# Performance work log

Measured on AMD Instinct MI355X. Metric: run time of the kernel, lower is better.

The kernel has to match this reference:

```python
"""Hybrid interleaved backbone for a flow-matching / diffusion generator over latent tokens.

Inputs:
  x     (BATCH, SEQ, D_MODEL)     noisy latent tokens on a GRID_W-wide grid (row = t // GRID_W, col = t % GRID_W)
  c     (BATCH, D_MODEL)          per-sample conditioning vector (timestep + pooled condition)
  ctx   (BATCH, CTX_LEN, D_MODEL) context tokens, an un-noised prefix sharing the trunk weights
  c_ctx (D_MODEL,)                learned constant conditioning vector for context tokens
  plus all per-layer parameters.
Output:
  (BATCH, SEQ, D_MODEL) final-RMSNormed latent stream.

Layer i uses mixer (i mod 2): 0 = multi-head latent attention (low-rank KV, decoupled 2-D axial rotary key),
1 = grouped Fourier token mixing (real part of 2-D DFT over (positions, group channels)). Each mixer branch carries
a SiLU gate path from the same input projection (Mamba-block style) and replaces the channel mixer.
"""
import math
import jax, jax.numpy as jnp
from jax import lax

D_MODEL = 1024
BATCH = 4
SEQ = 8192
DEPTH = 4

GRID_W = 64
CTX_LEN = 256
N_MIXERS = 2
NORM_EPS = 1e-6

MLA_HEADS = 8
QK_NOPE = 128
QK_ROPE = 64
V_DIM = 128
Q_LORA = 256
KV_LORA = 128
MLA_WIDTH = MLA_HEADS * V_DIM
MLA_IN_WIDTH = Q_LORA + KV_LORA + QK_ROPE + MLA_WIDTH
ROPE_AXIS_DIM = QK_ROPE // 2
ROPE_THETA = 10000.0
Q_BLOCK = 128

FOURIER_WIDTH = D_MODEL
FOURIER_GROUPS = 8
FOURIER_GROUP_DIM = FOURIER_WIDTH // FOURIER_GROUPS

N_MLA_LAYERS = (DEPTH + 1) // 2
N_FOURIER_LAYERS = DEPTH // 2
ADA_STD = 0.5 * D_MODEL ** -0.5


def rms_norm(x, g):
    xf = x.astype(jnp.float32)
    y = xf * lax.rsqrt(jnp.mean(xf * xf, axis=-1, keepdims=True) + NORM_EPS)
    return (y * g.astype(jnp.float32)).astype(x.dtype)


def axial_rope_tables(row, col):
    inv_freq = 1.0 / (ROPE_THETA ** (jnp.arange(0, ROPE_AXIS_DIM, 2, dtype=jnp.float32) / ROPE_AXIS_DIM))
    ang_r = row.astype(jnp.float32)[:, None] * inv_freq[None, :]
    ang_c = col.astype(jnp.float32)[:, None] * inv_freq[None, :]
    return jnp.cos(ang_r), jnp.sin(ang_r), jnp.cos(ang_c), jnp.sin(ang_c)


def _rotate(t, cos, sin):
    t1, t2 = jnp.split(t, 2, axis=-1)
    return jnp.concatenate([t1 * cos - t2 * sin, t2 * cos + t1 * sin], axis=-1)


def apply_axial_rope(t, tables):
    cos_r, sin_r, cos_c, sin_c = [a.astype(t.dtype)[None, :, None, :] for a in tables]
    t_r, t_c = jnp.split(t, 2, axis=-1)
    return jnp.concatenate([_rotate(t_r, cos_r, sin_r), _rotate(t_c, cos_c, sin_c)], axis=-1)


def mla_query(c_q, g_qa, w_qup):
    b, t, _ = c_q.shape
    q = (rms_norm(c_q, g_qa) @ w_qup).reshape(b, t, MLA_HEADS, QK_NOPE + QK_ROPE)
    return q[..., :QK_NOPE], q[..., QK_NOPE:]


def mla_keyvalue(c_kv, g_kva, w_kvup):
    b, t, _ = c_kv.shape
    kv = (rms_norm(c_kv, g_kva) @ w_kvup).reshape(b, t, MLA_HEADS, QK_NOPE + V_DIM)
    return kv[..., :QK_NOPE], kv[..., QK_NOPE:]


def assemble_keys(k_nope, k_pe):
    return jnp.concatenate([k_nope, jnp.broadcast_to(k_pe, k_nope.shape[:-1] + (QK_ROPE,))], axis=-1)


def dense_attention(q, k, v):
    scale = 1.0 / math.sqrt(QK_NOPE + QK_ROPE)
    s = jnp.einsum('bqhd,bkhd->bhqk', q, k).astype(jnp.float32) * scale
    p = jax.nn.softmax(s, axis=-1).astype(v.dtype)
    return jnp.einsum('bhqk,bkhd->bqhd', p, v)


def latent_attention(q, k_lat, v_lat, k_ctx, v_ctx):
    b, t, h, dk = q.shape
    k_all = jnp.concatenate([k_ctx, k_lat], axis=1)
    v_all = jnp.concatenate([v_ctx, v_lat], axis=1)
    nb = t // Q_BLOCK
    qb = q.reshape(b, nb, Q_BLOCK, h, dk).transpose(1, 0, 2, 3, 4)
    o = lax.map(lambda qblk: dense_attention(qblk, k_all, v_all), qb)
    return o.transpose(1, 0, 2, 3, 4).reshape(b, t, h * V_DIM)


def fourier_mix(u, w_in, w_out):
    proj = u @ w_in
    z, gate = proj[..., :FOURIER_WIDTH], proj[..., FOURIER_WIDTH:]
    b, t, _ = z.shape
    zg = z.reshape(b, t, FOURIER_GROUPS, FOURIER_GROUP_DIM).astype(jnp.float32)
    y = jnp.fft.fftn(zg, axes=(1, 3), norm="ortho").real.astype(u.dtype).reshape(b, t, FOURIER_WIDTH)
    return (y * jax.nn.silu(gate)) @ w_out


def ada_params(cond_act, w, b):
    mod = cond_act @ w + b
    return jnp.split(mod, 3, axis=-1)


def setup_inputs(seed: int = 0) -> dict:
    key = jax.random.key(seed)
    ks = jax.random.split(key, 16)
    n = jax.random.normal
    f32 = jnp.float32
    return {
        "x": n(ks[0], (BATCH, SEQ, D_MODEL), f32),
        "c": n(ks[1], (BATCH, D_MODEL), f32),
        "ctx": n(ks[2], (BATCH, CTX_LEN, D_MODEL), f32),
        "c_ctx": n(ks[3], (D_MODEL,), f32),
        "norm_g": 1.0 + 0.02 * n(ks[4], (DEPTH, D_MODEL), f32),
        "w_ada": ADA_STD * n(ks[5], (DEPTH, D_MODEL, 3 * D_MODEL), f32),
        "b_ada": 0.02 * n(ks[6], (DEPTH, 3 * D_MODEL), f32),
        "mla_w_in": D_MODEL ** -0.5 * n(ks[7], (N_MLA_LAYERS, D_MODEL, MLA_IN_WIDTH), f32),
        "mla_g_qa": 1.0 + 0.02 * n(ks[8], (N_MLA_LAYERS, Q_LORA), f32),
        "mla_w_qup": Q_LORA ** -0.5 * n(ks[9], (N_MLA_LAYERS, Q_LORA, MLA_HEADS * (QK_NOPE + QK_ROPE)), f32),
        "mla_g_kva": 1.0 + 0.02 * n(ks[10], (N_MLA_LAYERS, KV_LORA), f32),
        "mla_w_kvup": KV_LORA ** -0.5 * n(ks[11], (N_MLA_LAYERS, KV_LORA, MLA_HEADS * (QK_NOPE + V_DIM)), f32),
        "mla_w_out": MLA_WIDTH ** -0.5 * n(ks[12], (N_MLA_LAYERS, MLA_WIDTH, D_MODEL), f32),
        "fno_w_in": D_MODEL ** -0.5 * n(ks[13], (N_FOURIER_LAYERS, D_MODEL, 2 * FOURIER_WIDTH), f32),
        "fno_w_out": FOURIER_WIDTH ** -0.5 * n(ks[14], (N_FOURIER_LAYERS, FOURIER_WIDTH, D_MODEL), f32),
        "final_g": 1.0 + 0.02 * n(ks[15], (D_MODEL,), f32),
    }


def reference(x, c, ctx, c_ctx, norm_g, w_ada, b_ada, mla_w_in, mla_g_qa, mla_w_qup, mla_g_kva,
              mla_w_kvup, mla_w_out, fno_w_in, fno_w_out, final_g):
    n_tok = x.shape[1]
    rows = n_tok // GRID_W
    row = jnp.repeat(jnp.arange(rows, dtype=jnp.int32), GRID_W)
    col = jnp.tile(jnp.arange(GRID_W, dtype=jnp.int32), rows)
    rope = axial_rope_tables(row, col)

    act_lat = jax.nn.silu(c)
    act_ctx = jax.nn.silu(c_ctx)
    h_lat, h_ctx = x, ctx
    kv_lo, kv_hi = Q_LORA, Q_LORA + KV_LORA
    pe_hi = kv_hi + QK_ROPE

    for i in range(DEPTH):
        mixer = i % N_MIXERS
        idx = i // N_MIXERS
        ctx_later = any(j % N_MIXERS == 0 for j in range(i + 1, DEPTH))

        sh_l, sc_l, gt_l = ada_params(act_lat, w_ada[i], b_ada[i])
        u_lat = rms_norm(h_lat, norm_g[i]) * (1.0 + sc_l[:, None, :]) + sh_l[:, None, :]
        sh_c, sc_c, gt_c = ada_params(act_ctx, w_ada[i], b_ada[i])

        if mixer == 0:
            w_in = mla_w_in[idx]
            u_ctx = rms_norm(h_ctx, norm_g[i]) * (1.0 + sc_c) + sh_c
            p_lat = u_lat @ w_in
            qn_l, qp_l = mla_query(p_lat[..., :kv_lo], mla_g_qa[idx], mla_w_qup[idx])
            kn_l, v_l = mla_keyvalue(p_lat[..., kv_lo:kv_hi], mla_g_kva[idx], mla_w_kvup[idx])
            kp_l = apply_axial_rope(p_lat[..., None, kv_hi:pe_hi], rope)
            q_l = jnp.concatenate([qn_l, apply_axial_rope(qp_l, rope)], axis=-1)
            k_l = assemble_keys(kn_l, kp_l)
            if ctx_later:
                p_ctx = u_ctx @ w_in
            else:
                p_ctx = u_ctx @ w_in[:, kv_lo:pe_hi]
                p_ctx = jnp.concatenate([jnp.zeros(p_ctx.shape[:-1] + (kv_lo,), p_ctx.dtype), p_ctx], axis=-1) if False else p_ctx
            off = 0 if not ctx_later else kv_lo
            kn_c, v_c = mla_keyvalue(p_ctx[..., off:off + KV_LORA], mla_g_kva[idx], mla_w_kvup[idx])
            k_c = assemble_keys(kn_c, p_ctx[..., None, off + KV_LORA:off + KV_LORA + QK_ROPE])

            o_lat = latent_attention(q_l, k_l, v_l, k_c, v_c)
            y_lat = (o_lat * jax.nn.silu(p_lat[..., pe_hi:])) @ mla_w_out[idx]
            if ctx_later:
                qn_c, qp_c = mla_query(p_ctx[..., :kv_lo], mla_g_qa[idx], mla_w_qup[idx])
                q_c = jnp.concatenate([qn_c, qp_c], axis=-1)
                b_, t_c = h_ctx.shape[0], h_ctx.shape[1]
                o_ctx = dense_attention(q_c, k_c, v_c).reshape(b_, t_c, MLA_WIDTH)
                y_ctx = (o_ctx * jax.nn.silu(p_ctx[..., pe_hi:])) @ mla_w_out[idx]
                h_ctx = h_ctx + gt_c * y_ctx
            h_lat = h_lat + gt_l[:, None, :] * y_lat
        else:
            y_lat = fourier_mix(u_lat, fno_w_in[idx], fno_w_out[idx])
            if ctx_later:
                u_ctx = rms_norm(h_ctx, norm_g[i]) * (1.0 + sc_c) + sh_c
                h_ctx = h_ctx + gt_c * fourier_mix(u_ctx, fno_w_in[idx], fno_w_out[idx])
            h_lat = h_lat + gt_l[:, None, :] * y_lat

    return rms_norm(h_lat, final_g)
```

## Files before the change

kernel.hip:

```cpp
#include <hip/hip_runtime.h>
#include <hip/hip_cooperative_groups.h>
#include <cstdio>
#include <cstdint>
namespace cg = cooperative_groups;

#ifndef MK_SINGLE
#define MK_SINGLE 1
#endif

#define LAS __attribute__((address_space(3)))
typedef unsigned short bf16_t;
typedef short bf16x8 __attribute__((ext_vector_type(8)));
typedef float f32x4 __attribute__((ext_vector_type(4)));
typedef float f32x16 __attribute__((ext_vector_type(16)));
typedef unsigned u32x4 __attribute__((ext_vector_type(4)));
typedef unsigned u32x2 __attribute__((ext_vector_type(2)));

constexpr int D = 1024, NB = 4, T = 8192, TC = 256, ML = NB * T, MC = NB * TC, M = ML + MC;
constexpr int H = 8, DQK = 192, DV = 128, TK = TC + T;
constexpr float EPS = 1e-6f;
constexpr float QSCALE = 0.07216878364870323f * 1.4426950408889634f;
constexpr int NPH = 22;

constexpr size_t MiB = 1u << 20;
// ... 276 lines not shown
                for (int bj = 0; bj < 2; ++bj) {
                    const int cbase = u.pn * 256 + bj * 128 + wc * 32, col8 = cbase + 8 * fq;
                    f32x4 v0 = av[bj][0], v1 = av[bj][1];
                    if (cbase < 384) { store8(CQKV + (unsigned)row * 512 + col8, v0, v1); }
                    else if (cbase < 448) {
                        store8(CQKV + (unsigned)row * 512 + col8, v0, v1);
                        const int half = (cbase - 384) >> 5;
                        if (row < ML) { const int t = row & (T - 1), pos = half ? (t & 63) : (t >> 6); rope8(v0, v1, rope + (pos * 16 + 4 * fq) * 2); }
                        int b, key; row_key(row, b, key);
                        u32x4 w; w.x = cvt_pk_bf16(v0[0], v0[1]); w.y = cvt_pk_bf16(v0[2], v0[3]); w.z = cvt_pk_bf16(v1[0], v1[1]); w.w = cvt_pk_bf16(v1[2], v1[3]);
                        bf16_t* kp = Kb + ((unsigned)(b * H) * TK + key) * DQK + 128 + half * 32 + 8 * fq;
#pragma unroll
                        for (int h = 0; h < H; ++h) *(u32x4*)(kp + (unsigned)h * TK * DQK) = w;
                    }
                    else if (cbase < 512) { unsigned z = 0u; asm volatile("" : "+v"(z)); *(u32x4*)(CQKV + (unsigned)row * 512 + col8) = (u32x4){z, z, z, z}; }
                    else {
                        f32x4 g0, g1;
#pragma unroll
                        for (int j = 0; j < 4; ++j) { g0[j] = silu_f(v0[j]); g1[j] = silu_f(v1[j]); }
                        store8(Gt + (unsigned)row * 1024 + (col8 - 512), g0, g1);
                    }
                }
            }
    }
};
struct EpiQup {
    bf16_t* Q; const float* SSQ; const float* rope;
    __device__ __forceinline__ void operator()(AccRef acc, const pg8::Unit& u, int wr, int wc, int fr, int fq) const {
        const int row0 = u.pm * 256 + wr * 64 + fr;
#pragma unroll
        for (int ai = 0; ai < 2; ++ai)
#pragma unroll
            for (int m = 0; m < 4; ++m) {
                __builtin_amdgcn_sched_barrier(0);
                const int row = row0 + ai * 128 + m * 16;
                const f32x4 sq = *(const f32x4*)(SSQ + (unsigned)row * 8);
                const float rs = QSCALE / sqrtf(((sq[0] + sq[1]) + (sq[2] + sq[3])) * (1.f / 256.f) + EPS);
#pragma unroll
                for (int bj = 0; bj < 2; ++bj) {
                    const int cbase = u.pn * 256 + bj * 128 + wc * 32;
                    f32x4 v0 = acc[ai][bj][m][0] * rs, v1 = acc[ai][bj][m][1] * rs;
                    int head, d;
                    if (cbase < 1024) { head = cbase >> 7; d = (cbase & 127) + 8 * fq; }
                    else { const int idx = (cbase - 1024) >> 5, half = idx & 1; head = idx >> 1; d = 128 + half * 32 + 8 * fq;
                        if (row < ML) { const int t = row & (T - 1), pos = half ? (t & 63) : (t >> 6); rope8(v0, v1, rope + (pos * 16 + 4 * fq) * 2); } }
                    store8(Q + ((unsigned)head * M + row) * DQK + d, v0, v1);
                }
            }
    }
};
struct EpiKVup {
    bf16_t* Kb; bf16_t* Vb; const float* SSQ;
    __device__ __forceinline__ void operator()(AccRef acc, const pg8::Unit& u, int wr, int wc, int fr, int fq) const {
        const int row0 = u.pm * 256 + wr * 64 + fr, head = u.pn;
#pragma unroll
        for (int ai = 0; ai < 2; ++ai)
#pragma unroll
            for (int m = 0; m < 4; ++m) {
                __builtin_amdgcn_sched_barrier(0);
                const int row = row0 + ai * 128 + m * 16;
                const f32x4 sq = *(const f32x4*)(SSQ + (unsigned)row * 8 + 4);
                const float rs = 1.f / sqrtf(((sq[0] + sq[1]) + (sq[2] + sq[3])) * (1.f / 128.f) + EPS);
                int b, key; row_key(row, b, key);
                const size_t kv = (unsigned)(b * H + head) * TK + key;
                store8(Kb + kv * DQK + wc * 32 + 8 * fq, acc[ai][0][m][0] * rs, acc[ai][0][m][1] * rs);
                store8(Vb + kv * DV + wc * 32 + 8 * fq, acc[ai][1][m][0] * rs, acc[ai][1][m][1] * rs);
            }
    }
};
struct EpiOut {
    const float* src_lat; const float* src_ctx; float* dst_lat; float* dst_ctx; const float* mod;
    const float* gs_next; bf16_t* Anext; float* SSQH;
    __device__ __forceinline__ void operator()(AccRef acc, const pg8::Unit& u, int wr, int wc, int fr, int fq) const {
        const int row0 = u.pm * 256 + wr * 64 + fr;
        const bool lat = u.pm * 256 < ML; const int r = lat ? (u.pm >> 5) : 4;
        const float* sb = lat ? src_lat + (unsigned)row0 * D : src_ctx + (unsigned)(row0 - ML) * D;
        float* db = lat ? dst_lat + (unsigned)row0 * D : dst_ctx + (unsigned)(row0 - ML) * D;
        const int c0 = u.pn * 256 + wc * 32 + 8 * fq;
        const float* gt = mod + r * 3072 + 2048 + c0;
        const f32x4 g00 = *(const f32x4*)(gt), g01 = *(const f32x4*)(gt + 4), g10 = *(const f32x4*)(gt + 128), g11 = *(const f32x4*)(gt + 132);
        f32x4 n00 = {1.f, 1.f, 1.f, 1.f}, n01 = n00, n10 = n00, n11 = n00;
        if (gs_next) { const float* gn = gs_next + r * 1024 + c0; n00 = *(const f32x4*)(gn); n01 = *(const f32x4*)(gn + 4); n10 = *(const f32x4*)(gn + 128); n11 = *(const f32x4*)(gn + 132); }
        f32x4 hc[4], hn[4];
        hc[0] = ld_nt4(sb + c0); hc[1] = ld_nt4(sb + c0 + 4); hc[2] = ld_nt4(sb + c0 + 128); hc[3] = ld_nt4(sb + c0 + 132);
#pragma unroll
        for (int i = 0; i < 8; ++i) {
            const int ai = i >> 2, m = i & 3, ro = (ai * 128 + m * 16) * D;
            if (i < 7) { const int rn = (((i + 1) >> 2) * 128 + ((i + 1) & 3) * 16) * D;
                hn[0] = ld_nt4(sb + rn + c0); hn[1] = ld_nt4(sb + rn + c0 + 4); hn[2] = ld_nt4(sb + rn + c0 + 128); hn[3] = ld_nt4(sb + rn + c0 + 132); }
            const f32x4 v00 = hc[0] + g00 * acc[ai][0][m][0], v01 = hc[1] + g01 * acc[ai][0][m][1], v10 = hc[2] + g10 * acc[ai][1][m][0], v11 = hc[3] + g11 * acc[ai][1][m][1];
            if (gs_next) { st_nt4(db + ro + c0, v00); st_nt4(db + ro + c0 + 4, v01); st_nt4(db + ro + c0 + 128, v10); st_nt4(db + ro + c0 + 132, v11); }
            else { *(f32x4*)(db + ro + c0) = v00; *(f32x4*)(db + ro + c0 + 4) = v01; *(f32x4*)(db + ro + c0 + 128) = v10; *(f32x4*)(db + ro + c0 + 132) = v11; }
            if (gs_next) {
                float ss = sumsq8(v00, v01) + sumsq8(v10, v11);
                const unsigned ao = (unsigned)(row0 + ai * 128 + m * 16) * 1024 + c0;
                store8(Anext + ao, v00 * n00, v01 * n01); store8(Anext + ao + 128, v10 * n10, v11 * n11);
                ss += shx(ss, 16, fr + 16 * fq); ss += shx(ss, 32, fr + 16 * fq);
                if (fq == 0) SSQH[(unsigned)(row0 + ai * 128 + m * 16) * 16 + u.pn * 4 + wc] = ss;
            }
#pragma unroll
            for (int q = 0; q < 4; ++q) hc[q] = hn[q];
        }
    }
};
struct EpiFnoIn {
    bf16_t* ZC; bf16_t* ZS; bf16_t* Gt; const float* SSQH; const float* cv;
    __device__ __forceinline__ void operator()(AccRef acc, const pg8::Unit& u, int wr, int wc, int fr, int fq) const {
        const int row0 = u.pm * 256 + wr * 64 + fr;
        float rs8[8];
#pragma unroll
        for (int i = 0; i < 4; ++i) rs8[i] = row_rstd(SSQH, row0 + i * 16);
        int rowb = row0 + 128; asm volatile("" : "+v"(rowb) : "v"(rs8[0]), "v"(rs8[1]), "v"(rs8[2]), "v"(rs8[3]));
#pragma unroll
        for (int i = 4; i < 8; ++i) rs8[i] = row_rstd(SSQH, rowb + (i & 3) * 16);
        asm volatile("" :: "v"(rs8[4]), "v"(rs8[5]), "v"(rs8[6]), "v"(rs8[7]));
        const float* cvr = cv + ((u.pm * 256 < ML) ? (u.pm >> 5) : 4) * 3072 + u.pn * 256 + wc * 32 + 8 * fq;
        const f32x4 cvq[2][2] = {{*(const f32x4*)(cvr), *(const f32x4*)(cvr + 4)}, {*(const f32x4*)(cvr + 128), *(const f32x4*)(cvr + 132)}};
#pragma unroll
        for (int ai = 0; ai < 2; ++ai)
#pragma unroll
            for (int m = 0; m < 4; ++m) {
                __builtin_amdgcn_sched_barrier(0);
                const int row = row0 + ai * 128 + m * 16;
                const float rsn = rs8[ai * 4 + m];
#pragma unroll
                for (int bj = 0; bj < 2; ++bj) {
                    const int col8 = u.pn * 256 + bj * 128 + wc * 32 + 8 * fq;
                    const f32x4 v0 = acc[ai][bj][m][0] * rsn + cvq[bj][0], v1 = acc[ai][bj][m][1] * rsn + cvq[bj][1];
                    if (u.pn < 4) store8(ZC + (unsigned)row * 1024 + col8, v0, v1);
                    else { f32x4 g0, g1;
#pragma unroll
                        for (int j = 0; j < 4; ++j) { g0[j] = silu_f(v0[j]); g1[j] = silu_f(v1[j]); }
                        store8(Gt + (unsigned)row * 1024 + (col8 - 1024), g0, g1); }
                }
            }
    }
};

__device__ __forceinline__ int rope_src(int j) { const int half = j >> 5, r = j & 31; return half * 32 + (r & 1) * 16 + (r >> 1); }
__device__ __forceinline__ int src_col(int kind, int n) {
    if (kind == 1) { if (n < 384) return n; if (n < 448) return 384 + rope_src(n - 384); if (n < 512) return -1; return n - 64; }
    if (kind == 2) { if (n < 1024) return (n >> 7) * 192 + (n & 127); const int mm = n - 1024; return (mm >> 6) * 192 + 128 + rope_src(mm & 63); }
    if (kind == 3) return 1024 + n;
    return n;
}
__device__ __forceinline__ void transpose_item(const float* W, int K, int Nsrc, bf16_t* WT, int Ndst, const float* gain, int kind, LAS float* scr, int item, int lane) {
    const int nblk = Ndst / 32, kb = item / nblk, nb = item % nblk, k0 = 64 * kb, n0 = 32 * nb;
    const int sc = src_col(kind, n0 + (lane & 31));
#pragma unroll
    for (int i = 0; i < 32; ++i) { const int kk = 2 * i + (lane >> 5);
        float v = (sc >= 0) ? ld_nt1(W + (size_t)(k0 + kk) * Nsrc + sc) : 0.f;
        if (gain) v *= gain[k0 + kk];
        scr[kk * 33 + (lane & 31)] = v; }
    LDS_WAIT(); asm volatile("" ::: "memory");
    const int c = lane & 7;
#pragma unroll
    for (int j = 0; j < 4; ++j) { const int n = (lane >> 3) + 8 * j; const LAS float* s = scr + (8 * c) * 33 + n;
        u32x4 o; o.x = cvt_pk_bf16(s[0 * 33], s[1 * 33]); o.y = cvt_pk_bf16(s[2 * 33], s[3 * 33]); o.z = cvt_pk_bf16(s[4 * 33], s[5 * 33]); o.w = cvt_pk_bf16(s[6 * 33], s[7 * 33]);
        *(u32x4*)(WT + (size_t)(n0 + n) * K + k0 + 8 * c) = o; }
    LDS_WAIT(); asm volatile("" ::: "memory");
}

__device__ __forceinline__ void phase_prologue(const Ctx& X, LAS unsigned char* lds) {
    const int tid_ = opaque_tid(), lane_ = tid_ & 63, wave_ = __builtin_amdgcn_readfirstlane(tid_ >> 6); (void)lane_; (void)wave_;

    unsigned char* ws = X.ws;
    {
        LAS float* scr = (LAS float*)(lds + wave_ * 8704);
        const int gw = X.bid * 8 + wave_, NGW = X.G * 8;
        constexpr int I_IN = 16 * 48, I_QUP = 4 * 48, I_KV = 2 * 64, I_OUT = 16 * 32, I_MLA = I_IN + I_QUP + I_KV + I_OUT, I_FIN = 16 * 64, I_FNO = I_FIN + I_OUT;
        constexpr int NIT = 2 * I_MLA + 2 * I_FNO;
        for (int it = gw; it < NIT; it += NGW) {
            int r = it;
            if (r < 2 * I_MLA) {
                const int l = r / I_MLA; r -= l * I_MLA;
// ... 234 lines not shown
typedef short s16x4 __attribute__((ext_vector_type(4)));
constexpr int SHM_V = 64 * 128 * 2, SHM_K = 64 * 192 * 2, OFF_V = 0, OFF_K = 3 * SHM_V, OFF_WS = OFF_K + 2 * SHM_K;
constexpr float THR2 = 8.f;
#define KSWZ(row, colB) ((((colB) >> 5) * 2048) + (row) * 32 + (((((colB) >> 4) & 1) ^ (((row) >> 3) & 1)) << 4))
#define SBAR() __builtin_amdgcn_sched_barrier(0)
__device__ __forceinline__ int crow(int r, int hi) { return (r & 3) + 8 * (r >> 2) + 4 * hi; }
__device__ __forceinline__ void partialSM(f32x16& p0, f32x16& p1, float& m_reg, float& mn, float& alpha) {
    float pmax = p0[0];
#pragma unroll
    for (int r = 1; r < 16; ++r) pmax = fmaxf(pmax, p0[r]);
#pragma unroll
    for (int r = 0; r < 16; ++r) pmax = fmaxf(pmax, p1[r]);
    { auto rr = __builtin_amdgcn_permlane32_swap(__float_as_uint(pmax), __float_as_uint(pmax), false, false);
      pmax = fmaxf(__uint_as_float(rr[0]), __uint_as_float(rr[1])); }
    if (__builtin_expect(__all(pmax - m_reg <= THR2), 1)) { mn = m_reg; alpha = 1.f; }
    else { mn = fmaxf(m_reg, pmax); alpha = __builtin_amdgcn_exp2f(m_reg - mn); m_reg = mn; }
#pragma unroll
    for (int r = 0; r < 16; ++r) p0[r] = p0[r] - mn;
#pragma unroll
    for (int r = 0; r < 16; ++r) p1[r] = p1[r] - mn;
#pragma unroll
    for (int r = 0; r < 16; ++r) p0[r] = __builtin_amdgcn_exp2f(p0[r]);
}
__device__ __forceinline__ void finishSM(f32x16& p0, f32x16& p1, float alpha, float& l_reg, bf16x8& pa0, bf16x8& pa1, bf16x8& pa2, bf16x8& pa3) {
#pragma unroll
    for (int r = 0; r < 16; ++r) p1[r] = __builtin_amdgcn_exp2f(p1[r]);
    float ps = 0;
#pragma unroll
    for (int r = 0; r < 16; ++r) ps += p0[r];
#pragma unroll
    for (int r = 0; r < 16; ++r) ps += p1[r];
    { auto rr = __builtin_amdgcn_permlane32_swap(__float_as_uint(ps), __float_as_uint(ps), false, false);
      ps = __uint_as_float(rr[0]) + __uint_as_float(rr[1]); }
    l_reg = l_reg * alpha + ps;
#define PK4(P, BASE, OUT) do { unsigned a0 = cvt_pk_bf16(P[BASE + 0], P[BASE + 1]), a1 = cvt_pk_bf16(P[BASE + 2], P[BASE + 3]);   \
    unsigned b0 = cvt_pk_bf16(P[BASE + 4], P[BASE + 5]), b1 = cvt_pk_bf16(P[BASE + 6], P[BASE + 7]);                              \
    auto r0 = __builtin_amdgcn_permlane32_swap(a0, b0, false, false); auto r1 = __builtin_amdgcn_permlane32_swap(a1, b1, false, false); \
    u32x4 w = {r0[0], r1[0], r0[1], r1[1]}; OUT = *reinterpret_cast<bf16x8*>(&w); } while (0)
    PK4(p0, 0, pa0); PK4(p0, 8, pa1); PK4(p1, 0, pa2); PK4(p1, 8, pa3);
#undef PK4
}
__device__ __forceinline__ void qkt(f32x16& p0, f32x16& p1, const char* Ks, const bf16x8* qr, int r32, int hi) {
    p0 = f32x16{}; p1 = f32x16{};
    const char* kb = Ks + r32 * 32 + ((hi ^ ((r32 >> 3) & 1)) << 4);
    bf16x8 ka[4], kc[4];
    __builtin_amdgcn_s_setprio(1);
#pragma unroll
    for (int d0 = 0; d0 < 4; ++d0) { ka[d0] = *reinterpret_cast<const bf16x8*>(kb + d0 * 2048); kc[d0] = *reinterpret_cast<const bf16x8*>(kb + d0 * 2048 + 1024); }
    __builtin_amdgcn_sched_group_barrier(0x100, 8, 0);
#pragma unroll
    for (int d0 = 0; d0 < 12; ++d0) {
        p0 = __builtin_amdgcn_mfma_f32_32x32x16_bf16(ka[d0 & 3], qr[d0], p0, 0, 0, 0);
        p1 = __builtin_amdgcn_mfma_f32_32x32x16_bf16(kc[d0 & 3], qr[d0], p1, 0, 0, 0);
        __builtin_amdgcn_sched_group_barrier(0x8, 2, 0);
        if (d0 + 4 < 12) { ka[d0 & 3] = *reinterpret_cast<const bf16x8*>(kb + (d0 + 4) * 2048); kc[d0 & 3] = *reinterpret_cast<const bf16x8*>(kb + (d0 + 4) * 2048 + 1024);
            __builtin_amdgcn_sched_group_barrier(0x100, 2, 0); }
    }
    __builtin_amdgcn_s_setprio(0);
}
__device__ __forceinline__ int v_st(int k, int c) { const int kk = (k & ~0xC) | ((k & 4) << 1) | ((k & 8) >> 1); return ((kk >> 3) * 4 + (c >> 5)) * 512 + ((kk & 7) * 32 + (c & 31)) * 2; }
__device__ __forceinline__ int v_rd_base(int lane) { return ((lane & 3) << 3) | (((lane >> 2) & 3) << 6) | (((lane >> 4) & 1) << 5) | (((lane >> 5) & 1) << 8); }
constexpr int v_rd_off(int d0, int ks, int half) { return d0 * 512 + ks * 4096 + half * 2048; }
typedef short v4i16_t __attribute__((ext_vector_type(4)));
__device__ __forceinline__ bf16x8 vfrag(const LAS char* p) {
    const v4i16_t l = __builtin_amdgcn_ds_read_tr16_b64_v4i16((LAS v4i16_t*)p), h = __builtin_amdgcn_ds_read_tr16_b64_v4i16((LAS v4i16_t*)(p + 2048));
    return (bf16x8){l[0], l[1], l[2], l[3], h[0], h[1], h[2], h[3]};
}
__device__ __forceinline__ void pv_d0(f32x16* o, int vb, bf16x8 pa0, bf16x8 pa1, bf16x8 pa2, bf16x8 pa3) {
    const LAS char* p = (const LAS char*)(uintptr_t)(unsigned)vb;
    bf16x8 vf[3];
#pragma unroll
    for (int i = 0; i < 3; ++i) vf[i] = vfrag(p + i * 4096);
    __builtin_amdgcn_sched_group_barrier(0x100, 6, 0);
#pragma unroll
    for (int i = 0; i < 16; ++i) {
        const int d0 = i >> 2, ks = i & 3;
        o[d0] = __builtin_amdgcn_mfma_f32_32x32x16_bf16(ks == 0 ? pa0 : ks == 1 ? pa1 : ks == 2 ? pa2 : pa3, vf[i % 3], o[d0], 0, 0, 0);
        __builtin_amdgcn_sched_group_barrier(0x8, 1, 0);
        if (i + 3 < 16) { const int n = i + 3; vf[i % 3] = vfrag(p + (n >> 2) * 512 + (n & 3) * 4096); __builtin_amdgcn_sched_group_barrier(0x100, 2, 0); }
    }
}
template <int VAR>
__device__ __forceinline__ void attn_unit(const bf16_t* __restrict__ Qb, const bf16_t* __restrict__ Kh, const bf16_t* __restrict__ Vh, const bf16_t* Grow, bf16_t* Orow,
                                          int seq, char* lds) {
    const int tid = opaque_tid();
    const int wid = tid >> 6, lane = tid & 63, r32 = lane & 31, hi = lane >> 5;
    char* V_lds = lds + OFF_V; char* K_lds = lds + OFF_K;
    float* wsc = (float*)(lds + OFF_WS) + wid * 64; float* li_l = wsc; float* al_l = wsc + 32;
    float m_reg = -1e30f, l_reg = 0; f32x16 o[4] = {}; bf16x8 qr[12];
    const bf16_t* Qw = Qb + (unsigned)(wid * 32 + r32) * DQK + hi * 8;
#pragma unroll
    for (int d0 = 0; d0 < 12; ++d0) qr[d0] = *reinterpret_cast<const bf16x8*>(Qw + d0 * 16);
    const int sr = tid >> 4, sc = (tid & 15) * 8, vst0 = v_st(sr, sc), vst1 = v_st(32 + sr, sc);
    const int kr2 = tid >> 3, kc2 = 128 + (tid & 7) * 8;
    const int kst0 = KSWZ(sr, sc * 2), kst1 = KSWZ(32 + sr, sc * 2), kst2 = KSWZ(kr2, kc2 * 2);
    const int vb0 = (int)(uintptr_t)V_lds + v_rd_base(lane);
    bf16x8 vs0, vs1, ks0, ks1, ks2;
#define SLOAD(k0) do { vs0 = *(const bf16x8*)(Vh + (unsigned)((k0) + sr) * DV + sc); vs1 = *(const bf16x8*)(Vh + (unsigned)((k0) + 32 + sr) * DV + sc); \
    ks0 = *(const bf16x8*)(Kh + (unsigned)((k0) + sr) * DQK + sc); ks1 = *(const bf16x8*)(Kh + (unsigned)((k0) + 32 + sr) * DQK + sc); ks2 = *(const bf16x8*)(Kh + (unsigned)((k0) + kr2) * DQK + kc2); } while (0)
#define SWRITE(ko_, vo_) do { *(bf16x8*)(V_lds + (vo_) + vst0) = vs0; *(bf16x8*)(V_lds + (vo_) + vst1) = vs1; \
    *(bf16x8*)(K_lds + (ko_) + kst0) = ks0; *(bf16x8*)(K_lds + (ko_) + kst1) = ks1; *(bf16x8*)(K_lds + (ko_) + kst2) = ks2; } while (0)
#define SWAIT() asm volatile("s_waitcnt vmcnt(0)" ::: "memory")
#define RESC(a) do { if (__any((a) < 1.f)) { if (hi == 0) al_l[r32] = (a); asm volatile("s_waitcnt lgkmcnt(0)" ::: "memory"); \
    _Pragma("unroll") for (int d = 0; d < 4; ++d) _Pragma("unroll") for (int r = 0; r < 16; ++r) o[d][r] *= al_l[crow(r, hi)]; } } while (0)
    f32x16 p0, p1; float mn, al; bf16x8 pa0, pa1, pa2, pa3; const int NT = seq / 64;
    const bool lead = wid < 4;
    SLOAD(0); SWAIT(); SWRITE(0, 0); __syncthreads();
    SLOAD(64);
    int vo_prev = 0, vo_cur = 0, vo_next = SHM_V;
    for (int j = 0; j < NT; ++j) {
        const int ko = (j & 1) * SHM_K;
        if (!lead && j > 0) pv_d0(o, vb0 + vo_prev, pa0, pa1, pa2, pa3);
        qkt(p0, p1, K_lds + ko, qr, r32, hi);
        __builtin_amdgcn_s_setprio(2); partialSM(p0, p1, m_reg, mn, al); RESC(al);
        finishSM(p0, p1, al, l_reg, pa0, pa1, pa2, pa3); __builtin_amdgcn_s_setprio(0);
        if (j + 1 < NT) { SWAIT(); SWRITE(SHM_K - ko, vo_next); }
        if (j + 2 < NT) SLOAD((j + 2) * 64);
        if (lead) pv_d0(o, vb0 + vo_cur, pa0, pa1, pa2, pa3);
        __syncthreads();
        vo_prev = vo_cur; vo_cur = vo_next; vo_next = (vo_next == 2 * SHM_V) ? 0 : vo_next + SHM_V;
    }
    if (!lead) pv_d0(o, vb0 + vo_prev, pa0, pa1, pa2, pa3);
    if (hi == 0) li_l[r32] = l_reg;
    __syncthreads();
    const int te = opaque_tid(), wide = te >> 6, lanee = te & 63, r32e = te & 31, hie = (te >> 5) & 1;
    const float* lie = (const float*)(lds + OFF_WS) + wide * 64 + 4 * hie;
    unsigned short* ost = (unsigned short*)(lds + wide * 8192) + hie * 4 * 128 + r32e;
#pragma unroll
    for (int r = 0; r < 16; ++r) { const int oc = (r & 3) + 8 * (r >> 2); const float rl = __builtin_amdgcn_rcpf(lie[oc]);
#pragma unroll
        for (int d0 = 0; d0 < 4; ++d0) ost[oc * 128 + d0 * 32] = f2bf(o[d0][r] * rl); }
    asm volatile("s_waitcnt lgkmcnt(0)" ::: "memory");
#pragma unroll
    for (int i = 0; i < 8; ++i) { const int c = lanee + 64 * i, row = c >> 4, ch = c & 15;
        const u32x4 ov = *(const u32x4*)(lds + wide * 8192 + row * 256 + ch * 16);
        const unsigned goff = (unsigned)(wide * 32 + row) * 1024 + ch * 8;
        const u32x4 gv = *(const u32x4*)(Grow + goff);
        u32x4 w;
        w.x = cvt_pk_bf16(bf_lo(ov.x) * bf_lo(gv.x), bf_hi(ov.x) * bf_hi(gv.x)); w.y = cvt_pk_bf16(bf_lo(ov.y) * bf_lo(gv.y), bf_hi(ov.y) * bf_hi(gv.y));
        w.z = cvt_pk_bf16(bf_lo(ov.z) * bf_lo(gv.z), bf_hi(ov.z) * bf_hi(gv.z)); w.w = cvt_pk_bf16(bf_lo(ov.w) * bf_lo(gv.w), bf_hi(ov.w) * bf_hi(gv.w));
        *(u32x4*)(Orow + goff) = w; }
    __syncthreads();
#undef SLOAD
#undef SWRITE
#undef SWAIT
#undef RESC
}
}

template <int VAR>
__device__ __forceinline__ void phase_attn(const Ctx& X, char* lds, bool with_ctx) {
    const bf16_t* Qg = (const bf16_t*)(X.ws + WS_Q); const bf16_t* Kg = (const bf16_t*)(X.ws + WS_K); const bf16_t* Vg = (const bf16_t*)(X.ws + WS_V);
    const bf16_t* Gt = (const bf16_t*)(X.ws + WS_G); bf16_t* OG = (bf16_t*)(X.ws + (VAR ? WS_UR : WS_G));
    if (with_ctx) {
        for (int u = X.bid; u < NB * H; u += X.G) { const int b = u >> 3, h = u & 7, row0 = ML + b * TC;
            att::attn_unit<VAR>(Qg + ((size_t)h * M + row0) * DQK, Kg + (size_t)(b * H + h) * TK * DQK, Vg + (size_t)(b * H + h) * TK * DV,
                           Gt + (size_t)row0 * 1024 + h * 128, OG + (size_t)row0 * 1024 + h * 128, TC, lds); }
    }
    const int vcu = (X.G % 8 == 0) ? (X.bid % 8) * (X.G / 8) + X.bid / 8 : X.bid;
    for (int u = vcu; u < NB * H * (T / 256); u += X.G) { const int bh = u >> 5, b = bh >> 3, h = bh & 7, row0 = b * T + (u & 31) * 256;
        att::attn_unit<VAR>(Qg + ((size_t)h * M + row0) * DQK, Kg + (size_t)bh * TK * DQK, Vg + (size_t)bh * TK * DV,
                       Gt + (size_t)row0 * 1024 + h * 128, OG + (size_t)row0 * 1024 + h * 128, TK, lds); }
}


namespace fft {
typedef short v4i16_t __attribute__((ext_vector_type(4)));
using att::s16x4;
__device__ __forceinline__ bf16x8 bfrag(const LAS char* p) {
    const v4i16_t l = __builtin_amdgcn_ds_read_tr16_b64_v4i16((LAS v4i16_t*)p), h = __builtin_amdgcn_ds_read_tr16_b64_v4i16((LAS v4i16_t*)(p + 2048));
    return (bf16x8){l[0], l[1], l[2], l[3], h[0], h[1], h[2], h[3]};
}
}

__device__ __forceinline__ unsigned cvt_pk_vis(float lo, float hi) { return cvt_pk_bf16(lo, hi); }
__device__ __forceinline__ bf16x8 pack8(const f32x16& a, int base) {
    u32x4 w; w.x = cvt_pk_vis(a[base + 0], a[base + 1]); w.y = cvt_pk_vis(a[base + 2], a[base + 3]); w.z = cvt_pk_vis(a[base + 4], a[base + 5]); w.w = cvt_pk_vis(a[base + 6], a[base + 7]);
    return *reinterpret_cast<bf16x8*>(&w);
}
__device__ __forceinline__ void phase_fft1(const Ctx& X, LAS unsigned char* lds) {
    const int tid = opaque_tid(), wid = __builtin_amdgcn_readfirstlane(tid >> 6), lane = tid & 63, r32 = lane & 31, hi = lane >> 5;
    const int nb = wid & 3, mk = wid >> 2;
    const bf16_t* ZC = (const bf16_t*)(X.ws + WS_ZC);
    bf16_t* UR = (bf16_t*)(X.ws + WS_UR); bf16_t* UI = (bf16_t*)(X.ws + WS_UI);
    const bf16_t* A1 = (const bf16_t*)(X.ws + WS_A1); const float* TW = (const float*)(X.ws + WS_TW); const bf16_t* FT = (const bf16_t*)(X.ws + WS_FT);
    bf16x8 aR[8], aI[8];
#pragma unroll
    for (int k = 0; k < 8; ++k) { aR[k] = *(const bf16x8*)(A1 + (mk * 32 + r32) * 128 + k * 16 + hi * 8); aI[k] = *(const bf16x8*)(A1 + (64 + mk * 32 + r32) * 128 + k * 16 + hi * 8); }
    __syncthreads();
#pragma unroll
    for (int i = 0; i < 8; ++i) { const int idx = tid + 512 * i, n = idx >> 4, ch = idx & 15; *(LAS u32x4*)(lds + 16384 + n * 256 + ((ch ^ (n & 15)) << 4)) = *(const u32x4*)(FT + n * 128 + ch * 8); }
    const int zr0 = tid >> 4, zch = tid & 15;
    const int zst0 = zr0 * 256 + ((zch ^ (zr0 & 15)) << 4), zst1 = zst0 + 32 * 256;
    const LAS unsigned char* zrd = lds + r32 * 256;
    const LAS unsigned char* frd = lds + 16384 + (nb * 32 + r32) * 256;
    const int sw = r32 & 15;
    LAS unsigned short* OR_ = (LAS unsigned short*)(lds + 81920); LAS unsigned short* OI_ = (LAS unsigned short*)(lds + 98304);
    bf16x8 c0, c1;
#define F1_LOAD(it) do { const int b_ = (it) >> 10, t2_ = ((it) >> 3) & 127, g_ = (it) & 7; const unsigned o0 = (unsigned)(b_ * T + t2_ + 128 * zr0) * 1024 + g_ * 128 + zch * 8; \
        c0 = *(const bf16x8*)(ZC + o0); c1 = *(const bf16x8*)(ZC + o0 + 32 * 128 * 1024); } while (0)
    int it = X.bid;
    if (it < 4096) F1_LOAD(it);
    for (; it < 4096; it += X.G) {
        const int b = it >> 10, t2 = (it >> 3) & 127, g = it & 7;
        *(LAS bf16x8*)(lds + zst0) = c0; *(LAS bf16x8*)(lds + zst1) = c1;
        __syncthreads();
        if (it + X.G < 4096) F1_LOAD(it + X.G);
        f32x16 zc0 = {}, zc1 = {}, zs0 = {}, zs1 = {};
#pragma unroll
        for (int ks = 0; ks < 8; ++ks) { const int co = ((2 * ks + hi) ^ sw) << 4;
            const bf16x8 a0 = *(const LAS bf16x8*)(zrd + co), a1 = *(const LAS bf16x8*)(zrd + 8192 + co);
            const bf16x8 bc = *(const LAS bf16x8*)(frd + co), bs = *(const LAS bf16x8*)(frd + 32768 + co);
            zc0 = __builtin_amdgcn_mfma_f32_32x32x16_bf16(a0, bc, zc0, 0, 0, 0); zc1 = __builtin_amdgcn_mfma_f32_32x32x16_bf16(a1, bc, zc1, 0, 0, 0);
            zs0 = __builtin_amdgcn_mfma_f32_32x32x16_bf16(a0, bs, zs0, 0, 0, 0); zs1 = __builtin_amdgcn_mfma_f32_32x32x16_bf16(a1, bs, zs1, 0, 0, 0); }
        f32x16 accR = {}, accI = {};
#define F1_STEP(K8, SRC, BASE) do { const bf16x8 B = pack8(SRC, BASE); accR = __builtin_amdgcn_mfma_f32_32x32x16_bf16(aR[K8], B, accR, 0, 0, 0); accI = __builtin_amdgcn_mfma_f32_32x32x16_bf16(aI[K8], B, accI, 0, 0, 0); } while (0)
        F1_STEP(0, zc0, 0); F1_STEP(1, zc0, 8); F1_STEP(2, zc1, 0); F1_STEP(3, zc1, 8);
        F1_STEP(4, zs0, 0); F1_STEP(5, zs0, 8); F1_STEP(6, zs1, 0); F1_STEP(7, zs1, 8);
#undef F1_STEP
        const float* twp = TW + (t2 * 64 + mk * 32 + 4 * hi) * 2;
#pragma unroll
        for (int r = 0; r < 16; ++r) { const int oc = (r & 3) + 8 * (r >> 2); const float c = twp[oc * 2], sn = twp[oc * 2 + 1];
            const float ur = accR[r] * c + accI[r] * sn, ui = accI[r] * c - accR[r] * sn; const int k1 = mk * 32 + oc + 4 * hi;
            OR_[k1 * 128 + nb * 32 + r32] = f2bf(ur); OI_[k1 * 128 + nb * 32 + r32] = f2bf(ui); }
        __syncthreads();
#pragma unroll
        for (int i = 0; i < 2; ++i) { const int c = tid + 512 * i, k1 = c >> 4, ch = c & 15; const unsigned go = (unsigned)(b * T + k1 * 128 + t2) * 1024 + g * 128 + ch * 8;
            *(u32x4*)(UR + go) = *(const LAS u32x4*)(lds + 81920 + k1 * 256 + ch * 16); *(u32x4*)(UI + go) = *(const LAS u32x4*)(lds + 98304 + k1 * 256 + ch * 16); }
    }
#undef F1_LOAD
    __syncthreads();
}
__device__ __forceinline__ void phase_ctx_chan(const Ctx& X, LAS unsigned char* lds) {
    const int tid = opaque_tid();
    bf16_t* ZC = (bf16_t*)(X.ws + WS_ZC); bf16_t* ZS = (bf16_t*)(X.ws + WS_ZS);
    LAS float* zt = (LAS float*)lds; LAS float* cs = zt + 8 * 128; LAS float* sn = cs + 128;
    __syncthreads();
    if (tid < 128) { cs[tid] = cospif(tid * (1.f / 64.f)); sn[tid] = sinpif(tid * (1.f / 64.f)); }
    const int r = tid >> 6, kq = tid & 63;
    for (int it = X.bid; it < 1024; it += X.G) {
        const int rc = it >> 3, g = it & 7;
        __syncthreads();
        { const int idx = tid * 2, row = idx >> 7, c = idx & 127; const unsigned v = *(const unsigned*)(ZC + (unsigned)(ML + rc * 8 + row) * 1024 + g * 128 + c); zt[row * 128 + c] = bf_lo(v); zt[row * 128 + c + 1] = bf_hi(v); }
        __syncthreads();
        float ac0 = 0.f, as0 = 0.f, ac1 = 0.f, as1 = 0.f;
// ... 251 lines not shown
```

Measured before the change: 4.848 ms.

## Prefetch next attention unit's Q and first K/V tile during epilogue

```diff
diff --git a/kernel.hip b/kernel.hip
--- a/kernel.hip
+++ b/kernel.hip
@@ -382,15 +382,14 @@
         f32x4 n00 = {1.f, 1.f, 1.f, 1.f}, n01 = n00, n10 = n00, n11 = n00;
         if (gs_next) { const float* gn = gs_next + r * 1024 + c0; n00 = *(const f32x4*)(gn); n01 = *(const f32x4*)(gn + 4); n10 = *(const f32x4*)(gn + 128); n11 = *(const f32x4*)(gn + 132); }
         f32x4 hc[4], hn[4];
-        hc[0] = ld_nt4(sb + c0); hc[1] = ld_nt4(sb + c0 + 4); hc[2] = ld_nt4(sb + c0 + 128); hc[3] = ld_nt4(sb + c0 + 132);
+        hc[0] = *(const f32x4*)(sb + c0); hc[1] = *(const f32x4*)(sb + c0 + 4); hc[2] = *(const f32x4*)(sb + c0 + 128); hc[3] = *(const f32x4*)(sb + c0 + 132);
 #pragma unroll
         for (int i = 0; i < 8; ++i) {
             const int ai = i >> 2, m = i & 3, ro = (ai * 128 + m * 16) * D;
             if (i < 7) { const int rn = (((i + 1) >> 2) * 128 + ((i + 1) & 3) * 16) * D;
-                hn[0] = ld_nt4(sb + rn + c0); hn[1] = ld_nt4(sb + rn + c0 + 4); hn[2] = ld_nt4(sb + rn + c0 + 128); hn[3] = ld_nt4(sb + rn + c0 + 132); }
+                hn[0] = *(const f32x4*)(sb + rn + c0); hn[1] = *(const f32x4*)(sb + rn + c0 + 4); hn[2] = *(const f32x4*)(sb + rn + c0 + 128); hn[3] = *(const f32x4*)(sb + rn + c0 + 132); }
             const f32x4 v00 = hc[0] + g00 * acc[ai][0][m][0], v01 = hc[1] + g01 * acc[ai][0][m][1], v10 = hc[2] + g10 * acc[ai][1][m][0], v11 = hc[3] + g11 * acc[ai][1][m][1];
-            if (gs_next) { st_nt4(db + ro + c0, v00); st_nt4(db + ro + c0 + 4, v01); st_nt4(db + ro + c0 + 128, v10); st_nt4(db + ro + c0 + 132, v11); }
-            else { *(f32x4*)(db + ro + c0) = v00; *(f32x4*)(db + ro + c0 + 4) = v01; *(f32x4*)(db + ro + c0 + 128) = v10; *(f32x4*)(db + ro + c0 + 132) = v11; }
+            *(f32x4*)(db + ro + c0) = v00; *(f32x4*)(db + ro + c0 + 4) = v01; *(f32x4*)(db + ro + c0 + 128) = v10; *(f32x4*)(db + ro + c0 + 132) = v11;
             if (gs_next) {
                 float ss = sumsq8(v00, v01) + sumsq8(v10, v11);
                 const unsigned ao = (unsigned)(row0 + ai * 128 + m * 16) * 1024 + c0;
@@ -791,20 +790,22 @@
 }
 template <int VAR>
 __device__ __forceinline__ void attn_unit(const bf16_t* __restrict__ Qb, const bf16_t* __restrict__ Kh, const bf16_t* __restrict__ Vh, const bf16_t* Grow, bf16_t* Orow,
-                                          int seq, char* lds) {
+                                          int seq, char* lds, bf16x8 (&qr)[12], bf16x8 (&stg)[5], bool pre, bool has_next, const bf16_t* Qn, const bf16_t* Kn, const bf16_t* Vn) {
     const int tid = opaque_tid();
     const int wid = tid >> 6, lane = tid & 63, r32 = lane & 31, hi = lane >> 5;
     char* V_lds = lds + OFF_V; char* K_lds = lds + OFF_K;
     float* wsc = (float*)(lds + OFF_WS) + wid * 64; float* li_l = wsc; float* al_l = wsc + 32;
-    float m_reg = -1e30f, l_reg = 0; f32x16 o[4] = {}; bf16x8 qr[12];
-    const bf16_t* Qw = Qb + (unsigned)(wid * 32 + r32) * DQK + hi * 8;
-#pragma unroll
-    for (int d0 = 0; d0 < 12; ++d0) qr[d0] = *reinterpret_cast<const bf16x8*>(Qw + d0 * 16);
+    float m_reg = -1e30f, l_reg = 0; f32x16 o[4] = {};
+    const unsigned qlo = (unsigned)(wid * 32 + r32) * DQK + hi * 8;
+    if (!pre) {
+#pragma unroll
+        for (int d0 = 0; d0 < 12; ++d0) qr[d0] = *reinterpret_cast<const bf16x8*>(Qb + qlo + d0 * 16);
+    }
     const int sr = tid >> 4, sc = (tid & 15) * 8, vst0 = v_st(sr, sc), vst1 = v_st(32 + sr, sc);
     const int kr2 = tid >> 3, kc2 = 128 + (tid & 7) * 8;
     const int kst0 = KSWZ(sr, sc * 2), kst1 = KSWZ(32 + sr, sc * 2), kst2 = KSWZ(kr2, kc2 * 2);
     const int vb0 = (int)(uintptr_t)V_lds + v_rd_base(lane);
-    bf16x8 vs0, vs1, ks0, ks1, ks2;
+    bf16x8 &vs0 = stg[0], &vs1 = stg[1], &ks0 = stg[2], &ks1 = stg[3], &ks2 = stg[4];
 #define SLOAD(k0) do { vs0 = *(const bf16x8*)(Vh + (unsigned)((k0) + sr) * DV + sc); vs1 = *(const bf16x8*)(Vh + (unsigned)((k0) + 32 + sr) * DV + sc); \
     ks0 = *(const bf16x8*)(Kh + (unsigned)((k0) + sr) * DQK + sc); ks1 = *(const bf16x8*)(Kh + (unsigned)((k0) + 32 + sr) * DQK + sc); ks2 = *(const bf16x8*)(Kh + (unsigned)((k0) + kr2) * DQK + kc2); } while (0)
 #define SWRITE(ko_, vo_) do { *(bf16x8*)(V_lds + (vo_) + vst0) = vs0; *(bf16x8*)(V_lds + (vo_) + vst1) = vs1; \
@@ -814,7 +815,8 @@
     _Pragma("unroll") for (int d = 0; d < 4; ++d) _Pragma("unroll") for (int r = 0; r < 16; ++r) o[d][r] *= al_l[crow(r, hi)]; } } while (0)
     f32x16 p0, p1; float mn, al; bf16x8 pa0, pa1, pa2, pa3; const int NT = seq / 64;
     const bool lead = wid < 4;
-    SLOAD(0); SWAIT(); SWRITE(0, 0); __syncthreads();
+    if (!pre) SLOAD(0);
+    SWAIT(); SWRITE(0, 0); __syncthreads();
     SLOAD(64);
     int vo_prev = 0, vo_cur = 0, vo_next = SHM_V;
     for (int j = 0; j < NT; ++j) {
@@ -830,6 +832,12 @@
         vo_prev = vo_cur; vo_cur = vo_next; vo_next = (vo_next == 2 * SHM_V) ? 0 : vo_next + SHM_V;
     }
     if (!lead) pv_d0(o, vb0 + vo_prev, pa0, pa1, pa2, pa3);
+    if (has_next) {
+#pragma unroll
+        for (int d0 = 0; d0 < 12; ++d0) qr[d0] = *reinterpret_cast<const bf16x8*>(Qn + qlo + d0 * 16);
+        vs0 = *(const bf16x8*)(Vn + (unsigned)(sr) * DV + sc); vs1 = *(const bf16x8*)(Vn + (unsigned)(32 + sr) * DV + sc);
+        ks0 = *(const bf16x8*)(Kn + (unsigned)(sr) * DQK + sc); ks1 = *(const bf16x8*)(Kn + (unsigned)(32 + sr) * DQK + sc); ks2 = *(const bf16x8*)(Kn + (unsigned)(kr2) * DQK + kc2);
+    }
     if (hi == 0) li_l[r32] = l_reg;
     __syncthreads();
     const int te = opaque_tid(), wide = te >> 6, lanee = te & 63, r32e = te & 31, hie = (te >> 5) & 1;
@@ -861,15 +869,21 @@
 __device__ __forceinline__ void phase_attn(const Ctx& X, char* lds, bool with_ctx) {
     const bf16_t* Qg = (const bf16_t*)(X.ws + WS_Q); const bf16_t* Kg = (const bf16_t*)(X.ws + WS_K); const bf16_t* Vg = (const bf16_t*)(X.ws + WS_V);
     const bf16_t* Gt = (const bf16_t*)(X.ws + WS_G); bf16_t* OG = (bf16_t*)(X.ws + (VAR ? WS_UR : WS_G));
+    bf16x8 qr[12], stg[5];
     if (with_ctx) {
         for (int u = X.bid; u < NB * H; u += X.G) { const int b = u >> 3, h = u & 7, row0 = ML + b * TC;
             att::attn_unit<VAR>(Qg + ((size_t)h * M + row0) * DQK, Kg + (size_t)(b * H + h) * TK * DQK, Vg + (size_t)(b * H + h) * TK * DV,
-                           Gt + (size_t)row0 * 1024 + h * 128, OG + (size_t)row0 * 1024 + h * 128, TC, lds); }
+                           Gt + (size_t)row0 * 1024 + h * 128, OG + (size_t)row0 * 1024 + h * 128, TC, lds, qr, stg, false, false, Qg, Kg, Vg); }
     }
     const int vcu = (X.G % 8 == 0) ? (X.bid % 8) * (X.G / 8) + X.bid / 8 : X.bid;
+    bool pre = false;
     for (int u = vcu; u < NB * H * (T / 256); u += X.G) { const int bh = u >> 5, b = bh >> 3, h = bh & 7, row0 = b * T + (u & 31) * 256;
+        const int u2 = u + X.G; const bool hn = u2 < NB * H * (T / 256);
+        const int bh2 = u2 >> 5, b2 = bh2 >> 3, h2 = bh2 & 7, row2 = b2 * T + (u2 & 31) * 256;
         att::attn_unit<VAR>(Qg + ((size_t)h * M + row0) * DQK, Kg + (size_t)bh * TK * DQK, Vg + (size_t)bh * TK * DV,
-                       Gt + (size_t)row0 * 1024 + h * 128, OG + (size_t)row0 * 1024 + h * 128, TK, lds); }
+                       Gt + (size_t)row0 * 1024 + h * 128, OG + (size_t)row0 * 1024 + h * 128, TK, lds, qr, stg, pre, hn,
+                       hn ? Qg + ((size_t)h2 * M + row2) * DQK : Qg, hn ? Kg + (size_t)bh2 * TK * DQK : Kg, hn ? Vg + (size_t)bh2 * TK * DV : Vg);
+        pre = hn; }
 }
 
 
```

Result: faster. 4.723 ms (-2.6%).
